# Performance work log

Measured on AMD Instinct MI355X. Metric: run time of the kernel, lower is better.

## Reference

```python
"""One layer of a hybrid bidirectional encoder trunk applied to two request batches with shared weights.

Layer (sandwich norm, parallel head groups):
  h   = RMSNorm_pre_mix(x)
  u   = h @ W_in  -> columns split into [attn q|k|v (3*512) | hgrn q (512) | f_fwd (512) | f_bwd (512) | i (512) | out gate (512)]
  A   = LongNet-style dilated sliding-window attention, 8 heads x 64, partial rotary (first 16 dims),
        branches (window, dilation) = (128,1), (512,4), (2048,16), centred, merged by softmax denominators
  G   = bidirectional HGRN2 (4 heads, key/forget expansion 128, value 128), chunkwise, two directions summed,
        per-head RMSNorm and SiLU output gate
  x   = x + RMSNorm_post_mix(concat(A, G) @ W_out)
  x   = x + RMSNorm_post_ffn(SwiGLU(RMSNorm_pre_ffn(x)))
Inputs:  x_prompt (BATCH, SEQ, D_MODEL), x_sample (DEC_BATCH, DEC_SEQ, D_MODEL), weights.
Outputs: (y_prompt (BATCH, SEQ, D_MODEL), y_sample (DEC_BATCH, DEC_SEQ, D_MODEL)).
"""
import jax, jax.numpy as jnp
from jax import lax
import numpy as np

D_MODEL = 1024
BATCH = 2
SEQ = 16384
DEPTH = 1
DEC_BATCH = 8
DEC_SEQ = 4096

MIX_WIDTH = D_MODEL
ATT_HEADS = 8
ATT_HEAD_DIM = 64
ATT_WIDTH = ATT_HEADS * ATT_HEAD_DIM
DILATED_BRANCHES = ((128, 1), (512, 4), (2048, 16))
ATT_BLOCK = 64
ROT_DIM = ATT_HEAD_DIM // 4
ROPE_THETA = 500000.0
HG_HEADS = 4
HG_DK = 128
HG_DV = 128
HG_WIDTH = HG_HEADS * HG_DV
HG_CHUNK = 64
IN_WIDTH = 3 * ATT_WIDTH + 5 * HG_WIDTH
D_FF = ((8 * D_MODEL // 3 + 255) // 256) * 256
NORM_EPS = 1e-6
NEG_FILL = -1e30


def rmsnorm(x, g):
    x32 = x.astype(jnp.float32)
    y = x32 * lax.rsqrt(jnp.mean(x32 * x32, axis=-1, keepdims=True) + NORM_EPS)
    return (y * g.astype(jnp.float32)).astype(x.dtype)


def partial_rope(t, pos):
    t32 = t.astype(jnp.float32)
    inv_freq = ROPE_THETA ** (-jnp.arange(0, ROT_DIM, 2, dtype=jnp.float32) / ROT_DIM)
    ang = pos[:, None] * inv_freq[None, :]
    cos = jnp.cos(ang)[None, :, None, :]
    sin = jnp.sin(ang)[None, :, None, :]
    half = ROT_DIM // 2
    x1 = t32[..., :half]
    x2 = t32[..., half:ROT_DIM]
    rot = jnp.concatenate([x1 * cos - x2 * sin, x2 * cos + x1 * sin, t32[..., ROT_DIM:]], axis=-1)
    return rot


def dilated_branch(q, k, v, window, dil):
    """Centred dilated window: query p attends to p + j*dil, |j| <= window/(2*dil).
    q,k,v: (B, S, H, D) float32. Returns normalised output (B,S,H,D) and log-denominator (B,S,H)."""
    B, S, H, D = q.shape
    L = S // dil
    half = window // (2 * dil)
    assert half <= ATT_BLOCK
    nb = -(-L // ATT_BLOCK)
    Lp = nb * ATT_BLOCK

    def to_sub(t):
        return t.reshape(B, L, dil, H, D).transpose(0, 2, 1, 3, 4)

    qs = jnp.pad(to_sub(q), ((0, 0), (0, 0), (0, Lp - L), (0, 0), (0, 0)))
    qs = qs.reshape(B, dil, nb, ATT_BLOCK, H, D)

    def band(t):
        tp = jnp.pad(to_sub(t), ((0, 0), (0, 0), (ATT_BLOCK, Lp - L + ATT_BLOCK), (0, 0), (0, 0)))
        tp = tp.reshape(B, dil, nb + 2, ATT_BLOCK, H, D)
        return jnp.concatenate([tp[:, :, :-2], tp[:, :, 1:-1], tp[:, :, 2:]], axis=3)

    kb = band(k)
    vb = band(v)
    qi = jnp.arange(ATT_BLOCK)[:, None]
    kj = jnp.arange(3 * ATT_BLOCK)[None, :]
    in_band = jnp.abs(kj - ATT_BLOCK - qi) <= half
    j_abs = jnp.arange(nb)[:, None, None] * ATT_BLOCK - ATT_BLOCK + kj[None]
    mask = in_band[None] & (j_abs >= 0) & (j_abs < L)

    s = jnp.einsum('bgnqhd,bgnkhd->bgnhqk', qs, kb) * (D ** -0.5)
    s = jnp.where(mask[None, None, :, None], s, NEG_FILL)
    m = jnp.max(s, axis=-1, keepdims=True)
    p = jnp.exp(s - m)
    l = jnp.sum(p, axis=-1)
    o = jnp.einsum('bgnhqk,bgnkhd->bgnqhd', p, vb) / l.transpose(0, 1, 2, 4, 3)[..., None]
    lse = (m[..., 0] + jnp.log(l)).transpose(0, 1, 2, 4, 3)
    o = o.reshape(B, dil, Lp, H, D)[:, :, :L].transpose(0, 2, 1, 3, 4).reshape(B, S, H, D)
    lse = lse.reshape(B, dil, Lp, H)[:, :, :L].transpose(0, 2, 1, 3).reshape(B, S, H)
    return o, lse


def dilated_attention(q, k, v):
    outs = []
    lses = []
    for window, dil in DILATED_BRANCHES:
        o, lse = dilated_branch(q, k, v, window, dil)
        outs.append(o)
        lses.append(lse)
    w = jax.nn.softmax(jnp.stack(lses, axis=0), axis=0)
    out = w[0][..., None] * outs[0]
    for b in range(1, len(outs)):
        out = out + w[b][..., None] * outs[b]
    return out


def hgrn2_chunk_scan(q, k, v, logf):
    """S_t = diag(f_t) S_{t-1} + k_t outer v_t (k_t = 1 - f_t), o_t = S_t^T q_t; chunkwise.
    q,k,logf: (B,S,H,DK); v: (B,S,H,DV), float32. Returns (B,S,H,DV)."""
    B, S, H, DK = q.shape
    DV = v.shape[-1]
    N = S // HG_CHUNK

    def chunks(t):
        return t.reshape(B, N, HG_CHUNK, H, t.shape[-1]).transpose(1, 0, 3, 2, 4)

    tril = jnp.tril(jnp.ones((HG_CHUNK, HG_CHUNK), dtype=bool))[:, :, None]

    def step(state, xs):
        qc, kc, vc, gc = xs
        b = jnp.cumsum(gc, axis=2)
        o_inter = jnp.einsum('bhck,bhkv->bhcv', qc * jnp.exp(b), state)
        diff = b[:, :, :, None, :] - b[:, :, None, :, :]
        decay = jnp.where(tril, jnp.exp(jnp.minimum(diff, 0.0)), 0.0)
        a = jnp.einsum('bhtk,bhsk,bhtsk->bhts', qc, kc, decay)
        o = o_inter + jnp.einsum('bhts,bhsv->bhtv', a, vc)
        b_last = b[:, :, -1:, :]
        new_state = jnp.exp(b_last[:, :, 0, :])[..., None] * state + jnp.einsum(
            'bhck,bhcv->bhkv', kc * jnp.exp(b_last - b), vc)
        return new_state, o

    init = jnp.zeros((B, H, DK, DV), jnp.float32)
    _, o = lax.scan(step, init, (chunks(q), chunks(k), chunks(v), chunks(logf)))
    return o.transpose(1, 0, 3, 2, 4).reshape(B, S, H, DV)


def hgrn2_bidirectional(q_raw, i_raw, zf_fwd, zf_bwd, lb_f, lb_b, g_norm, gate):
    B, S, _ = q_raw.shape
    q = jax.nn.silu(q_raw.astype(jnp.float32)).reshape(B, S, HG_HEADS, HG_DK)
    v = i_raw.astype(jnp.float32).reshape(B, S, HG_HEADS, HG_DV)

    def gates(z, lb):
        f = lb + (1.0 - lb) * jax.nn.sigmoid(z.astype(jnp.float32))
        return (1.0 - f).reshape(B, S, HG_HEADS, HG_DK), jnp.log(f).reshape(B, S, HG_HEADS, HG_DK)

    k_f, g_f = gates(zf_fwd, lb_f)
    o_f = hgrn2_chunk_scan(q, k_f, v, g_f)
    k_b, g_b = gates(zf_bwd, lb_b)
    flip = lambda t: jnp.flip(t, axis=1)
    o_b = flip(hgrn2_chunk_scan(flip(q), flip(k_b), flip(v), flip(g_b)))
    o = o_f + o_b
    o = o * lax.rsqrt(jnp.mean(o * o, axis=-1, keepdims=True) + NORM_EPS) * g_norm.astype(jnp.float32)
    o = o * jax.nn.silu(gate.astype(jnp.float32)).reshape(B, S, HG_HEADS, HG_DV)
    return o.reshape(B, S, HG_WIDTH)


def trunk(x, w_in, w_out, lb_fwd, lb_bwd, g_hgrn_norm, g_pre_mix, g_post_mix,
          g_pre_ffn, g_post_ffn, w_gate, w_up, w_down):
    B, S, _ = x.shape
    pos = jnp.arange(S, dtype=jnp.float32)
    lb_all_f = jnp.cumsum(jax.nn.softmax(lb_fwd.astype(jnp.float32), axis=0), axis=0)
    lb_all_b = jnp.cumsum(jax.nn.softmax(lb_bwd.astype(jnp.float32), axis=0), axis=0)
    for layer in range(DEPTH):
        h = rmsnorm(x, g_pre_mix[layer])
        u = h @ w_in[layer]
        offs = np.cumsum([0, ATT_WIDTH, ATT_WIDTH, ATT_WIDTH, HG_WIDTH, HG_WIDTH, HG_WIDTH, HG_WIDTH, HG_WIDTH])
        q_a, k_a, v_a, q_h, zf_f, zf_b, i_h, g_h = [u[..., int(offs[j]):int(offs[j + 1])] for j in range(8)]
        qa = partial_rope(q_a.reshape(B, S, ATT_HEADS, ATT_HEAD_DIM), pos)
        ka = partial_rope(k_a.reshape(B, S, ATT_HEADS, ATT_HEAD_DIM), pos)
        va = v_a.reshape(B, S, ATT_HEADS, ATT_HEAD_DIM).astype(jnp.float32)
        att = dilated_attention(qa, ka, va).reshape(B, S, ATT_WIDTH)
        hg = hgrn2_bidirectional(q_h, i_h, zf_f, zf_b, lb_all_f[layer], lb_all_b[layer],
                                 g_hgrn_norm[layer], g_h)
        mix = jnp.concatenate([att, hg], axis=-1).astype(x.dtype) @ w_out[layer]
        x = x + rmsnorm(mix, g_post_mix[layer])
        h = rmsnorm(x, g_pre_ffn[layer])
        ff = (jax.nn.silu(h @ w_gate[layer]) * (h @ w_up[layer])) @ w_down[layer]
        x = x + rmsnorm(ff, g_post_ffn[layer])
    return x


def setup_inputs(seed: int = 0) -> dict:
    key = jax.random.key(seed)
    ks = jax.random.split(key, 16)
    f32 = jnp.float32

    def nrm(k, shape, scale):
        return jax.random.normal(k, shape, f32) * scale

    def gain(k, shape):
        return 1.0 + 0.05 * jax.random.normal(k, shape, f32)

    return {
        "x_prompt": nrm(ks[0], (BATCH, SEQ, D_MODEL), 1.0),
        "x_sample": nrm(ks[1], (DEC_BATCH, DEC_SEQ, D_MODEL), 1.0),
        "w_in": nrm(ks[2], (DEPTH, D_MODEL, IN_WIDTH), D_MODEL ** -0.5),
        "w_out": nrm(ks[3], (DEPTH, MIX_WIDTH, D_MODEL), MIX_WIDTH ** -0.5),
        "lb_fwd": nrm(ks[4], (DEPTH + 1, HG_WIDTH), 0.5),
        "lb_bwd": nrm(ks[5], (DEPTH + 1, HG_WIDTH), 0.5),
        "g_hgrn_norm": gain(ks[6], (DEPTH, HG_DV)),
        "g_pre_mix": gain(ks[7], (DEPTH, D_MODEL)),
        "g_post_mix": gain(ks[8], (DEPTH, D_MODEL)),
        "g_pre_ffn": gain(ks[9], (DEPTH, D_MODEL)),
        "g_post_ffn": gain(ks[10], (DEPTH, D_MODEL)),
        "w_gate": nrm(ks[11], (DEPTH, D_MODEL, D_FF), D_MODEL ** -0.5),
        "w_up": nrm(ks[12], (DEPTH, D_MODEL, D_FF), D_MODEL ** -0.5),
        "w_down": nrm(ks[13], (DEPTH, D_FF, D_MODEL), D_FF ** -0.5),
    }


def reference(x_prompt, x_sample, w_in, w_out, lb_fwd, lb_bwd, g_hgrn_norm, g_pre_mix,
              g_post_mix, g_pre_ffn, g_post_ffn, w_gate, w_up, w_down):
    y_prompt = trunk(x_prompt, w_in, w_out, lb_fwd, lb_bwd, g_hgrn_norm, g_pre_mix, g_post_mix,
                     g_pre_ffn, g_post_ffn, w_gate, w_up, w_down)
    y_sample = trunk(x_sample, w_in, w_out, lb_fwd, lb_bwd, g_hgrn_norm, g_pre_mix, g_post_mix,
                     g_pre_ffn, g_post_ffn, w_gate, w_up, w_down)
    return (y_prompt, y_sample)
```

## Files before the change

### kernel.hip

```cpp
#include <hip/hip_runtime.h>
#include <hip/hip_cooperative_groups.h>
#include <cstdio>
#include <cstdint>
namespace cg = cooperative_groups;
namespace pg8 {
#define PG8_LAS __attribute__((address_space(3)))
typedef unsigned short bf16_t;
typedef short bf16x8 __attribute__((ext_vector_type(8)));
typedef float f32x4 __attribute__((ext_vector_type(4)));
typedef unsigned u32x4 __attribute__((ext_vector_type(4)));
constexpr int BM = 256, BK = 64, HALF = 128, HTB = HALF * BK * 2  , STAGE_BYTES = 8 * HTB, NXCD = 8, WGM = 8;

__host__ __device__ __forceinline__ int lds_byte(int r, int c) { const int st = (r >> 4) * 2 + (c >> 5), rr = r & 15, cc = c & 31, ob = rr * 64 + cc * 2; return st * 1024 + (ob ^ (((ob >> 9) & 1) << 5)); }
__host__ __device__ __forceinline__ void stage_rc(int b, int& R, int& C) { const int st = b / 1024, sb = b % 1024, swz = sb ^ (((sb >> 9) & 1) << 5); R = (st >> 1) * 16 + swz / 64; C = (st & 1) * 32 + (swz % 64) / 2; }
__host__ __device__ __forceinline__ int perm32(int rho) { const int n = rho >> 4, i = rho & 15; return 8 * (i >> 2) + 4 * n + (i & 3); }

struct Unit { int pm, pn; };
struct Gemm { const bf16_t* A; const bf16_t* Bt; int M, N, K; };

struct StaticOrder {
    int nM, nN, nwg, G, c;
    __host__ __device__ void init(int M, int N, int G_, int c_) { nM = M / BM; nN = N / BM; nwg = nM * nN; G = G_; c = c_; }
    __host__ __device__ bool next(int i, Unit& u) const {
        const long L = (long)i * G + c; if (L >= nwg) return false;
        int wgid = (int)L; { const int q = nwg / NXCD, r = nwg % NXCD, xcd = wgid % NXCD, off = wgid / NXCD; wgid = (xcd < r ? xcd * (q + 1) : r * (q + 1) + (xcd - r) * q) + off; }
        const int nig = WGM * nN, gid = wgid / nig, fm = gid * WGM, gsz = (nM - fm) < WGM ? (nM - fm) : WGM;
        u.pm = fm + ((wgid % nig) % gsz); u.pn = (wgid % nig) / gsz; return true;
    }
    __device__ __forceinline__ void a_ready(const Unit&) const {}
    __device__ __forceinline__ void done(const Unit&) const {}
};

typedef __bf16 bf16x2_t __attribute__((ext_vector_type(2)));
typedef float f32x2_t __attribute__((ext_vector_type(2)));
__device__ __forceinline__ unsigned cvt_pk_bf16(float lo, float hi) { f32x2_t v = {lo, hi}; bf16x2_t b = __builtin_convertvector(v, bf16x2_t); return __builtin_bit_cast(unsigned, b); }
typedef float f32x2 __attribute__((ext_vector_type(2)));
template <class Epi, class Sched, bool ALIGN_EPI = false, bool SP2 = false>
__device__ __forceinline__ void gemm_phase(PG8_LAS unsigned char* lds, const Gemm g, const Sched& S, const Epi& E) {
    const int tid = threadIdx.x, wid = __builtin_amdgcn_readfirstlane(tid >> 6), lane = tid & 63, wr = wid >> 2, wc = wid & 3, fr = lane & 15, fq = lane >> 4;
    const int K = g.K, nt = K / BK;
    unsigned voffA[2], voffB[2];
#pragma unroll
    for (int i = 0; i < 2; ++i) { int R, C; stage_rc(tid * 16 + i * 8192, R, C); const int Rb = Epi::PERM ? ((R & ~31) + perm32(R & 31)) : R;
        voffA[i] = (unsigned)(R * K + C) * 2u; voffB[i] = (unsigned)(Rb * K + C) * 2u; }
    const size_t kstep = (size_t)(BK * 2);
    const size_t hstep = (size_t)HALF * K * 2;
    const size_t tstep = 2 * hstep;
    const unsigned ldsw = (unsigned)wid * 1024u;
    const int aoff = lds_byte(wr * 64 + fr, fq * 8), boff = lds_byte(wc * 32 + fr, fq * 8);
#define PG8_SA(b, h) (((b) * 2 + (h)) * HTB)
#define PG8_SB(b, h) ((4 + (b) * 2 + (h)) * HTB)
#define PG8_STAGE(bufoff, gbase, voff) do { _Pragma("unroll") for (int _i = 0; _i < 2; ++_i) \
        __builtin_amdgcn_global_load_lds((const unsigned*)((const char*)(gbase) + (voff)[_i]), (PG8_LAS unsigned*)(lds + (bufoff) + ldsw + _i * 8192), 16, 0, 0); } while (0)
#define PG8_LDA(dst, b, h) do { _Pragma("unroll") for (int m = 0; m < 4; ++m) _Pragma("unroll") for (int k = 0; k < 2; ++k) dst[m][k] = *(const PG8_LAS bf16x8*)(lds + PG8_SA(b, h) + aoff + m * 2048 + k * 1024); } while (0)
// ... 101 lines not shown

#define LAS __attribute__((address_space(3)))
typedef unsigned short bf16_t;
using pg8::f32x4; using pg8::u32x4; using pg8::Unit; using pg8::cvt_pk_bf16;
typedef float f32x2v __attribute__((ext_vector_type(2)));
typedef unsigned u32x2v __attribute__((ext_vector_type(2)));

constexpr int T_ = 65536, DM = 1024, NIN = 4096, DFF = 2816, ROWS_P = 32768;
constexpr size_t MiB = 1u << 20;
constexpr float EPS = 1e-6f;
constexpr int LDS_BYTES = 147456;
constexpr size_t DO_XN = 0, DO_MIXIN = 0, DO_WIN = 128 * MiB, DO_ROPE = 136 * MiB, DO_WOUT = 137 * MiB;
constexpr size_t WS_U = 0;
constexpr size_t WS_MIX = 0;
constexpr size_t WS_WGU = 128 * MiB, WS_WDN = 139 * MiB, WS_SS1 = 145 * MiB, WS_SS2 = 149 * MiB, WS_HFF = 160 * MiB;
constexpr int UC_QA = 0, UC_KA = 512, UC_VA = 1024, UC_QH = 1536, UC_ZF = 2048, UC_ZB = 2560, UC_IH = 3072, UC_GH = 3584;

__device__ __forceinline__ float bf2f(unsigned short h) { return __uint_as_float((unsigned)h << 16); }
__device__ __forceinline__ unsigned short f2bf(float f) { unsigned u = __float_as_uint(f); return (unsigned short)((u + 0x7fffu + ((u >> 16) & 1u)) >> 16); }
__device__ __forceinline__ unsigned pk2(float lo, float hi) { return cvt_pk_bf16(lo, hi); }
__device__ __forceinline__ float silu_f(float x) { return x * __builtin_amdgcn_rcpf(1.f + __expf(-x)); }
__device__ __forceinline__ float sigmoid_f(float x) { return __builtin_amdgcn_rcpf(1.f + __expf(-x)); }
__device__ __forceinline__ int row_pos(int row) { return row < ROWS_P ? (row & 16383) : (row & 4095); }
__device__ __forceinline__ int row_S(int row) { return row < ROWS_P ? 16384 : 4096; }
__device__ __forceinline__ float wave_sum(float v) {
#pragma unroll
    for (int o = 1; o < 64; o <<= 1) v += __shfl_xor(v, o);
    return v;
}
__device__ __forceinline__ float wave_max(float v) {
#pragma unroll
// ... 58 lines not shown
            else XB_SPIN(xb_ld(&bar[XB_TOPGEN]) == tg, bar);
            __builtin_amdgcn_fence(__ATOMIC_ACQUIRE, "agent");
            xb_add(&bar[XB_XGEN(b.x)], 1u);
            asm volatile("s_waitcnt vmcnt(0)" ::: "memory");
        } else {
            XB_SPIN(xb_ld(&bar[XB_XGEN(b.x)]) == gen, bar);
            __builtin_amdgcn_fence(__ATOMIC_ACQUIRE, "agent");
            asm volatile("s_waitcnt vmcnt(0)" ::: "memory");
        }
    }
    __syncthreads();
}

struct EpiU {
    static constexpr bool PERM = true, AFTER_DRAIN = false;
    bf16_t* U; const float* rope;
    __device__ __forceinline__ void operator()(const f32x4 (&acc)[2][2][4][2], const Unit& u, int wr, int wc, int fr, int fq) const {
        const int row0 = u.pm * 256 + wr * 64 + fr, col0 = u.pn * 256 + wc * 32 + 8 * fq;
        const bool rope_tile = (u.pn < 4) && ((wc & 1) == 0);
        const float sc = (u.pn < 2) ? 0.125f : 1.0f;
        const float sgn = (fq == 0) ? -1.f : 1.f;
#pragma unroll
        for (int ai = 0; ai < 2; ++ai)
#pragma unroll
            for (int m = 0; m < 4; ++m) {
                const int row = row0 + ai * 128 + m * 16;
                bf16_t* rowp = U + (size_t)row * NIN + col0;
                f32x4 r0 = {1.f, 0.f, 1.f, 0.f}, r1 = r0, r2 = r0, r3 = r0;
                if (rope_tile) { const f32x4* rp = (const f32x4*)(rope + (size_t)row_pos(row) * 16); r0 = rp[0]; r1 = rp[1]; r2 = rp[2]; r3 = rp[3]; }
#pragma unroll
                for (int bj = 0; bj < 2; ++bj) {
                    f32x4 v0 = acc[ai][bj][m][0], v1 = acc[ai][bj][m][1];
                    if (rope_tile) {
                        f32x4 p0, p1;
#pragma unroll
                        for (int j = 0; j < 4; ++j) { p0[j] = __shfl_xor(v0[j], 16); p1[j] = __shfl_xor(v1[j], 16); }
                        if (fq < 2) {
                            v0[0] = v0[0] * r0[0] + sgn * p0[0] * r0[1]; v0[1] = v0[1] * r0[2] + sgn * p0[1] * r0[3];
                            v0[2] = v0[2] * r1[0] + sgn * p0[2] * r1[1]; v0[3] = v0[3] * r1[2] + sgn * p0[3] * r1[3];
                            v1[0] = v1[0] * r2[0] + sgn * p1[0] * r2[1]; v1[1] = v1[1] * r2[2] + sgn * p1[1] * r2[3];
                            v1[2] = v1[2] * r3[0] + sgn * p1[2] * r3[1]; v1[3] = v1[3] * r3[2] + sgn * p1[3] * r3[3];
                        }
                    }
                    v0 = v0 * sc; v1 = v1 * sc;
                    u32x4 w; w.x = cvt_pk_bf16(v0[0], v0[1]); w.y = cvt_pk_bf16(v0[2], v0[3]); w.z = cvt_pk_bf16(v1[0], v1[1]); w.w = cvt_pk_bf16(v1[2], v1[3]);
                    *(u32x4*)(rowp + bj * 128) = w;
                }
            }
    }
};
struct EpiRowSS {
    static constexpr bool PERM = true, AFTER_DRAIN = false;
    bf16_t* O; float* SS;
    __device__ __forceinline__ void operator()(const f32x4 (&acc)[2][2][4][2], const Unit& u, int wr, int wc, int fr, int fq) const {
        const int row0 = u.pm * 256 + wr * 64 + fr, col0 = u.pn * 256 + wc * 32 + 8 * fq;
#pragma unroll
        for (int ai = 0; ai < 2; ++ai)
#pragma unroll
            for (int m = 0; m < 4; ++m) {
                const int row = row0 + ai * 128 + m * 16;
                bf16_t* rowp = O + (size_t)row * DM + col0;
// ... 80 lines not shown
            for (int j = 0; j < 4; ++j) v[k][j] = xr[64 * j]; }
#pragma unroll
        for (int k = 0; k < 4; ++k) { s[k] = 0.f;
#pragma unroll
            for (int j = 0; j < 4; ++j) s[k] += (v[k][j][0] * v[k][j][0] + v[k][j][1] * v[k][j][1]) + (v[k][j][2] * v[k][j][2] + v[k][j][3] * v[k][j][3]); }
#pragma unroll
        for (int k = 0; k < 4; ++k) {
            const float rstd = rsqrtf(wave_sum(s[k]) * (1.f / DM) + EPS);
            u32x2v* o8 = (u32x2v*)(XN + (size_t)(m0 + k) * DM) + lane;
#pragma unroll
            for (int j = 0; j < 4; ++j) { u32x2v w; w.x = cvt_pk_bf16(v[k][j][0] * rstd, v[k][j][1] * rstd); w.y = cvt_pk_bf16(v[k][j][2] * rstd, v[k][j][3] * rstd); o8[64 * j] = w; }
        }
    }
}

__device__ __forceinline__ void attn_simple(const bf16_t* U, bf16_t* MIXIN, int gw, int ngw, int lane) {
    for (int item = gw; item < T_ * 8; item += ngw) {
        const int row = item >> 3, h = item & 7;
        const int pos = row_pos(row), S = row_S(row), base = row - pos;
        float q[64];
        { const u32x4* qp = (const u32x4*)(U + (size_t)row * NIN + UC_QA + h * 64);
#pragma unroll
          for (int c = 0; c < 8; ++c) { const u32x4 w = qp[c];
              q[8 * c + 0] = __uint_as_float(w.x << 16); q[8 * c + 1] = __uint_as_float(w.x & 0xffff0000u);
              q[8 * c + 2] = __uint_as_float(w.y << 16); q[8 * c + 3] = __uint_as_float(w.y & 0xffff0000u);
              q[8 * c + 4] = __uint_as_float(w.z << 16); q[8 * c + 5] = __uint_as_float(w.z & 0xffff0000u);
              q[8 * c + 6] = __uint_as_float(w.w << 16); q[8 * c + 7] = __uint_as_float(w.w & 0xffff0000u); } }
        float s[9];
#pragma unroll
        for (int b = 0; b < 3; ++b)
#pragma unroll
            for (int r = 0; r < 3; ++r) {
                const int dil = 1 << (2 * b), j = -64 + 64 * r + lane, kp = pos + j * dil;
                const bool valid = (r < 2 || lane == 0) && kp >= 0 && kp < S;
                float d = -1e30f;
                if (valid) {
                    const u32x4* kq = (const u32x4*)(U + (size_t)(base + kp) * NIN + UC_KA + h * 64);
                    float a = 0.f;
#pragma unroll
                    for (int c = 0; c < 8; ++c) { const u32x4 w = kq[c];
                        a += q[8 * c + 0] * __uint_as_float(w.x << 16) + q[8 * c + 1] * __uint_as_float(w.x & 0xffff0000u)
                           + q[8 * c + 2] * __uint_as_float(w.y << 16) + q[8 * c + 3] * __uint_as_float(w.y & 0xffff0000u)
                           + q[8 * c + 4] * __uint_as_float(w.z << 16) + q[8 * c + 5] * __uint_as_float(w.z & 0xffff0000u)
                           + q[8 * c + 6] * __uint_as_float(w.w << 16) + q[8 * c + 7] * __uint_as_float(w.w & 0xffff0000u); }
                    d = a;
                }
                s[b * 3 + r] = d;
            }
        float mx = s[0];
#pragma unroll
        for (int i = 1; i < 9; ++i) mx = fmaxf(mx, s[i]);
        mx = wave_max(mx);
        float l = 0.f;
#pragma unroll
        for (int i = 0; i < 9; ++i) { s[i] = __expf(s[i] - mx); l += s[i]; }
        l = wave_sum(l);
        float o = 0.f;
        const bf16_t* vbase = U + UC_VA + h * 64 + lane;
#pragma unroll
        for (int b = 0; b < 3; ++b)
#pragma unroll
            for (int r = 0; r < 3; ++r) {
                const int dil = 1 << (2 * b), cnt = (r < 2) ? 64 : 1;
                for (int jj = 0; jj < cnt; ++jj) {
                    const float pj = __shfl(s[b * 3 + r], jj);
                    const int kp = pos + (-64 + 64 * r + jj) * dil;
                    if (kp >= 0 && kp < S) o += pj * bf2f(vbase[(size_t)(base + kp) * NIN]);
                }
            }
        MIXIN[(size_t)row * DM + h * 64 + lane] = f2bf(o / l);
    }
}

namespace at {
typedef short bf16x8 __attribute__((ext_vector_type(8)));
typedef short s16x4 __attribute__((ext_vector_type(4)));
constexpr int OS = 65;
constexpr int L_OUT = 0, L_L = 256 * OS * 4, L_VS = L_L + 1024, VS_STRIDE = 144, VS_WAVE = 32 * VS_STRIDE, L_END = L_VS + 8 * VS_WAVE;
static_assert(L_END <= LDS_BYTES, "attention LDS map");

__device__ __forceinline__ void wave_tile(const bf16_t* U, LAS unsigned char* lds, int w, int lane, int base, int S, int P0, int h, int idx) {
    const int n = lane & 15, quad = lane >> 4;
    const int br = idx >> 4, sub = idx & 15;
    const int dsh = 2 * br, dil = 1 << dsh;
    const int r = br == 0 ? 0 : (br == 1 ? (sub & 3) : sub);
    const int mt = br == 0 ? sub : (br == 1 ? (sub >> 2) : 0);
    const int Lsub = S >> dsh, m0 = (P0 >> dsh) + 16 * mt;
    const bf16_t* Ub = U + (size_t)base * NIN + h * 64;
    bf16x8 qf[2];
    { const bf16_t* qp = Ub + (size_t)((m0 + n) * dil + r) * NIN + UC_QA + 8 * quad; qf[0] = *(const bf16x8*)qp; qf[1] = *(const bf16x8*)(qp + 32); }
    bf16x8 kf[9][2];
#pragma unroll
    for (int kt = 0; kt < 9; ++kt) {
        int mk = m0 - 64 + 16 * kt + n; mk = mk < 0 ? 0 : (mk >= Lsub ? Lsub - 1 : mk);
        const bf16_t* kp = Ub + (size_t)(mk * dil + r) * NIN + UC_KA + 8 * quad; kf[kt][0] = *(const bf16x8*)kp; kf[kt][1] = *(const bf16x8*)(kp + 32);
    }
    u32x4 vr[5][4];
#pragma unroll
    for (int t = 0; t < 5; ++t)
#pragma unroll
        for (int e = 0; e < 4; ++e) {
            const int id = lane + 64 * e, rho = id >> 3, ch = id & 7;
            int mk = m0 - 64 + 32 * t + rho; mk = mk < 0 ? 0 : (mk >= Lsub ? Lsub - 1 : mk);
            vr[t][e] = *(const u32x4*)(Ub + (size_t)(mk * dil + r) * NIN + UC_VA + 8 * ch);
        }
    unsigned pk[10][2];
    float lsum = 0.f;
#pragma unroll
    for (int kt = 0; kt < 9; ++kt) {
        f32x4 sc = {0.f, 0.f, 0.f, 0.f};
        sc = __builtin_amdgcn_mfma_f32_16x16x32_bf16(kf[kt][0], qf[0], sc, 0, 0, 0);
        sc = __builtin_amdgcn_mfma_f32_16x16x32_bf16(kf[kt][1], qf[1], sc, 0, 0, 0);
        float pv[4];
#pragma unroll
        for (int j = 0; j < 4; ++j) {
            const int ko = 16 * kt + 4 * quad + j, mk = m0 - 64 + ko;
            const bool valid = (ko >= n) && (ko <= n + 128) && (mk >= 0) && (mk < Lsub);
            const float e = __expf(fminf(sc[j], 80.f));
            pv[j] = valid ? e : 0.f; lsum += pv[j];
// ... 9 lines not shown
#pragma unroll
    for (int t = 0; t < 5; ++t) {
#pragma unroll
        for (int e = 0; e < 4; ++e) { const int id = lane + 64 * e, rho = id >> 3, ch = id & 7; *(LAS u32x4*)(vs + rho * VS_STRIDE + ch * 16) = vr[t][e]; }
        bf16x8 pf; { u32x4 pw = {pk[2 * t][0], pk[2 * t][1], pk[2 * t + 1][0], pk[2 * t + 1][1]}; pf = __builtin_bit_cast(bf16x8, pw); }
#pragma unroll
        for (int dt = 0; dt < 4; ++dt) {
            const int q = (lane & 15) >> 2, pp = lane & 3;
            const s16x4 lo = __builtin_amdgcn_ds_read_tr16_b64_v4i16((LAS s16x4*)(vs + (4 * quad + q) * VS_STRIDE + (16 * dt + 4 * pp) * 2));
            const s16x4 hi = __builtin_amdgcn_ds_read_tr16_b64_v4i16((LAS s16x4*)(vs + (16 + 4 * quad + q) * VS_STRIDE + (16 * dt + 4 * pp) * 2));
            const bf16x8 vf = {lo[0], lo[1], lo[2], lo[3], hi[0], hi[1], hi[2], hi[3]};
            ot[dt] = __builtin_amdgcn_mfma_f32_16x16x32_bf16(vf, pf, ot[dt], 0, 0, 0);
        }
    }
    const int posl = ((m0 + n) * dil + r) - P0;
    LAS float* op = (LAS float*)(lds + L_OUT) + posl * OS + 4 * quad;
    LAS float* lp = (LAS float*)(lds + L_L) + posl;
    if (br == 0) {
#pragma unroll
        for (int dt = 0; dt < 4; ++dt)
#pragma unroll
            for (int j = 0; j < 4; ++j) op[16 * dt + j] = ot[dt][j];
        if (quad == 0) *lp = lsum;
    } else {
        float old[16];
#pragma unroll
        for (int dt = 0; dt < 4; ++dt)
#pragma unroll
            for (int j = 0; j < 4; ++j) old[4 * dt + j] = op[16 * dt + j];
        const float lo = *lp;
#pragma unroll
        for (int dt = 0; dt < 4; ++dt)
#pragma unroll
            for (int j = 0; j < 4; ++j) op[16 * dt + j] = old[4 * dt + j] + ot[dt][j];
        if (quad == 0) *lp = lo + lsum;
    }
}

__device__ __forceinline__ void attn_phase(const bf16_t* U, bf16_t* MIXIN, LAS unsigned char* lds, int blk, int G) {
    const int tid = otid(), lane = tid & 63, w = __builtin_amdgcn_readfirstlane(tid >> 6);
    __syncthreads();
    for (int u = blk; u < 2048; u += G) {
        int grp = u >> 3, h = u & 7;
        if (G == 256) { const int x = u & 7, j = (u >> 3) & 31, e8 = u >> 8; h = j & 7; grp = 32 * x + 4 * e8 + (j >> 3); }
        const int row0 = grp * 256;
        const int base = row0 < ROWS_P ? (row0 & ~16383) : (ROWS_P + ((row0 - ROWS_P) & ~4095)), S = row0 < ROWS_P ? 16384 : 4096, P0 = row0 - base;
        for (int br = 0; br < 3; ++br) {
            wave_tile(U, lds, w, lane, base, S, P0, h, 16 * br + w);
            wave_tile(U, lds, w, lane, base, S, P0, h, 16 * br + w + 8);
            __syncthreads();
        }
        {
            const int pos = tid >> 1, half = tid & 1;
            const LAS float* op = (const LAS float*)(lds + L_OUT) + pos * OS + 32 * half;
            const float inv = 1.f / ((const LAS float*)(lds + L_L))[pos];
            unsigned wv[16];
#pragma unroll
            for (int d = 0; d < 16; ++d) wv[d] = cvt_pk_bf16(op[2 * d] * inv, op[2 * d + 1] * inv);
            u32x4* gp = (u32x4*)(MIXIN + (size_t)(row0 + pos) * DM + h * 64 + 32 * half);
#pragma unroll
            for (int c = 0; c < 4; ++c) gp[c] = (u32x4){wv[4 * c], wv[4 * c + 1], wv[4 * c + 2], wv[4 * c + 3]};
        }
        __syncthreads();
    }
}
}

__device__ __forceinline__ void hgrn_simple(const Params& p, const bf16_t* U, bf16_t* MIXIN, LAS unsigned char* lds, int blk, int nblk) {
    LAS f32x2v* fqb = (LAS f32x2v*)lds;
    LAS float* po = (LAS float*)(lds + 2048);
    const int tid = threadIdx.x, vcol = tid & 127, kq = tid >> 7;
    for (int item = blk; item < 40; item += nblk) {
        const int sb = item >> 2, hh = item & 3;
        const int base = sb < 2 ? sb * 16384 : ROWS_P + (sb - 2) * 4096, S = sb < 2 ? 16384 : 4096;
        for (int dir = 1; dir >= 0; --dir) {
            const float* lbr = dir ? p.lb_bwd : p.lb_fwd;
            float lb = 0.f;
            if (tid < 128) { const int c = hh * 128 + tid; lb = 1.f / (1.f + __expf(lbr[512 + c] - lbr[c])); }
            const int zcol = (dir ? UC_ZB : UC_ZF) + hh * 128;
            float St[32];
#pragma unroll
            for (int k = 0; k < 32; ++k) St[k] = 0.f;
            int buf = 0;
            __syncthreads();
            for (int i = 0; i < S; ++i) {
                const int t = dir ? (S - 1 - i) : i;
                const size_t ro = (size_t)(base + t) * NIN;
                if (tid < 128) { const float z = bf2f(U[ro + zcol + tid]), qr = bf2f(U[ro + UC_QH + hh * 128 + tid]);
                    const float f = lb + (1.f - lb) * sigmoid_f(z); fqb[buf * 128 + tid] = (f32x2v){f, silu_f(qr)}; }
                const float v = bf2f(U[ro + UC_IH + hh * 128 + vcol]);
                __syncthreads();
                if (kq == 0 && i > 0) {
                    const LAS float* pp = po + (buf ^ 1) * 512 + vcol; const float o = (pp[0] + pp[128]) + (pp[256] + pp[384]);
                    const int tp = dir ? (S - i) : (i - 1);
                    const size_t mo = (size_t)(base + tp) * DM + 512 + hh * 128 + vcol;
                    if (dir) MIXIN[mo] = f2bf(o); else MIXIN[mo] = f2bf(o + bf2f(MIXIN[mo]));
                }
                float part = 0.f;
#pragma unroll
                for (int kk = 0; kk < 32; ++kk) { const f32x2v fq = fqb[buf * 128 + kq * 32 + kk]; St[kk] = fq.x * St[kk] + (1.f - fq.x) * v; part += fq.y * St[kk]; }
                po[buf * 512 + kq * 128 + vcol] = part;
                buf ^= 1;
            }
            __syncthreads();
            if (kq == 0) {
                const LAS float* pp = po + (buf ^ 1) * 512 + vcol; const float o = (pp[0] + pp[128]) + (pp[256] + pp[384]);
                const int tp = dir ? 0 : (S - 1);
                const size_t mo = (size_t)(base + tp) * DM + 512 + hh * 128 + vcol;
                if (dir) MIXIN[mo] = f2bf(o); else MIXIN[mo] = f2bf(o + bf2f(MIXIN[mo]));
            }
        }
    }
}


namespace hg {
typedef short bf16x8 __attribute__((ext_vector_type(8)));
constexpr int SEG = 1024, NCH = 16, NITEM = 512;
constexpr int RS = 272, TS = 144;
constexpr int L_QT = 0, L_QR = 17408, L_KR = 34816, L_K0 = 52224, L_Q4 = 56576, L_KT = 60928, L_VT = 79360, L_ST = 97792, L_AB = 132608, L_TOT = 141824, L_BV = 143872, L_END = 144384;
static_assert(L_END <= LDS_BYTES, "hgrn LDS map");
constexpr size_t DO_STATE = 140 * MiB, DO_DEC = 172 * MiB, DO_OB = 176 * MiB, DO_INIT = 240 * MiB;

__device__ __forceinline__ int phys_row(int g, int dir, int lt) { return dir ? (g * SEG + SEG - 1 - lt) : (g * SEG + lt); }
__device__ __forceinline__ unsigned short bf1(float x) { __bf16 b = (__bf16)x; return __builtin_bit_cast(unsigned short, b); }
__device__ __forceinline__ bf16x8 ldfrag(LAS unsigned char* lds, int off, int stride, int row0, int kel, int lane) {
    return *(const LAS bf16x8*)(lds + off + (row0 + (lane & 15)) * stride + (kel + 8 * (lane >> 4)) * 2);
}
template <bool FULL>
__device__ __forceinline__ void load_raw(const bf16_t* U, int g, int dir, int ch, int i, int zcol, int qcol, int vcol, unsigned short (&rz)[16], unsigned short (&rq)[16], unsigned short (&rv)[16]) {
#pragma unroll
    for (int r = 0; r < 16; ++r) {
        const bf16_t* pr = U + (size_t)phys_row(g, dir, 64 * ch + 16 * i + r) * NIN;
        rz[r] = pr[zcol]; if (FULL) rq[r] = pr[qcol]; rv[r] = pr[vcol];
    }
}
template <bool FULL>
__device__ __forceinline__ void prep(LAS unsigned char* lds, int i, int c, float lb, const unsigned short (&rz)[16], const unsigned short (&rq)[16], const unsigned short (&rv)[16], float& bdec) {
    float f[16], e1[16], qs[16];
    float run = 1.f;
#pragma unroll
    for (int r = 0; r < 16; ++r) {
        const float fr = lb + (1.f - lb) * sigmoid_f(bf2f(rz[r]));
        f[r] = fr; run *= fr; e1[r] = run;
        if (FULL) qs[r] = silu_f(bf2f(rq[r])); else qs[r] = 0.f;
    }
    ((LAS float*)(lds + L_TOT))[i * 128 + c] = run;
    {
// ... 169 lines not shown
        __syncthreads();
        HG_ST_WRITE();
    }
#undef HG_ST_WRITE
}
}

__device__ __forceinline__ void hg_finalize(const Params& p, const bf16_t* U, bf16_t* MIXIN, int blk, int G, int wave, int lane) {
    const float gn0 = p.g_hgrn[2 * lane], gn1 = p.g_hgrn[2 * lane + 1];
    const bf16_t* OB = (const bf16_t*)((const unsigned char*)p.out + hg::DO_OB);
    const int gw = blk * 8 + wave, ngw = G * 8;
    for (int row = gw; row < T_; row += ngw) {
#pragma unroll
        for (int hh = 0; hh < 4; ++hh) {
            unsigned* mp = (unsigned*)(MIXIN + (size_t)row * DM + 512 + hh * 128) + lane;
            const unsigned w = *mp, gw2 = *((const unsigned*)(U + (size_t)row * NIN + UC_GH + hh * 128) + lane);
            const unsigned wb = *((const unsigned*)(OB + (size_t)row * 512 + hh * 128) + lane);
            const float o0 = __uint_as_float(w << 16) + __uint_as_float(wb << 16), o1 = __uint_as_float(w & 0xffff0000u) + __uint_as_float(wb & 0xffff0000u);
            const float g0 = __uint_as_float(gw2 << 16), g1 = __uint_as_float(gw2 & 0xffff0000u);
            const float rs = rsqrtf(wave_sum(o0 * o0 + o1 * o1) * (1.f / 128.f) + EPS);
            *mp = cvt_pk_bf16(o0 * rs * gn0 * silu_f(g0), o1 * rs * gn1 * silu_f(g1));
        }
    }
}

__device__ __forceinline__ void p6_rows(const Params& p, LAS unsigned char* lds, int gw, int ngw, int wave, int lane) {
    bf16_t* WGU = (bf16_t*)(p.ws + WS_WGU); bf16_t* WDN = (bf16_t*)(p.ws + WS_WDN);
    LAS float* scr = (LAS float*)(lds + wave * 16384);
    constexpr int I_G = 16 * 88, I_D = 44 * 32;
    for (int it = gw; it < 2 * I_G + I_D; it += ngw) {
        if (it < I_G) transpose_item(p.w_gate, DFF, 64 * (it / 88), 32 * (it % 88), p.g_pre_ffn, WGU, DM, RowGU{0}, scr, lane);
// ... 83 lines not shown
    const int G = gridDim.x, blk = blockIdx.x;
    const int gw = blk * 8 + wave, ngw = G * 8;
    unsigned char* dob = (unsigned char*)p.out;
    bf16_t* U = (bf16_t*)(p.ws + WS_U);
    bf16_t* MIXIN = (bf16_t*)(dob + DO_MIXIN);

    volatile LAS unsigned* bst = (volatile LAS unsigned*)(lds + LDS_BYTES - 16);
    if (tid < 2) bst[tid] = 0u;
    if (blk == 0) for (int i2 = tid; i2 < 3456; i2 += 512) __hip_atomic_store(g_bar + i2, 0u, __ATOMIC_RELAXED, __HIP_MEMORY_SCOPE_AGENT);
    p0_prologue(p, lds, gw, ngw, wave, lane);
    GSYNC();
    const XcdBarrier xbar = xcd_barrier_post(g_bar, bst);
#define XSYNC() xcd_barrier(xbar)
    {
        pg8::Gemm g{(const bf16_t*)(dob + DO_XN), (const bf16_t*)(dob + DO_WIN), T_, NIN, DM}; pg8::StaticOrder S; S.init(T_, NIN, G, blk);
        EpiU E{U, (const float*)(dob + DO_ROPE)};
        pg8::gemm_phase<EpiU, pg8::StaticOrder, true, true>(lds, g, S, E);
    }
    XSYNC();
    for (int lin = blk; lin < hg::NITEM; lin += G) hg::pass1(p, U, lds, hg::item_of(lin, G));
    at::attn_phase(U, MIXIN, lds, blk, G);
    XSYNC();
    hg::scan(p, blk * 512 + tid, G * 512);
    XSYNC();
    for (int lin = blk; lin < hg::NITEM; lin += G) hg::pass2(p, U, MIXIN, lds, hg::item_of(lin, G));
    XSYNC();
    hg_finalize(p, U, MIXIN, blk, G, wave, lane);
    XSYNC();
    {
        pg8::Gemm g{MIXIN, (const bf16_t*)(dob + DO_WOUT), T_, DM, DM}; pg8::StaticOrder S; S.init(T_, DM, G, blk);
        EpiRowSS E{(bf16_t*)(p.ws + WS_MIX), (float*)(p.ws + WS_SS1)};
        pg8::gemm_phase<EpiRowSS, pg8::StaticOrder, true, true>(lds, g, S, E);
    }
    XSYNC();
    p6_rows(p, lds, gw, ngw, wave, lane);
    XSYNC();
// ... 39 lines not shown
```

Measured before the change: 2.769 ms.

## Store attention Q/K/V in per-head dilation-permuted layout for contiguous window loads

```diff
diff --git a/kernel.hip b/kernel.hip
--- a/kernel.hip
+++ b/kernel.hip
@@ -37,7 +37,8 @@
 typedef float f32x2 __attribute__((ext_vector_type(2)));
 template <class Epi, class Sched, bool ALIGN_EPI = false, bool SP2 = false>
 __device__ __forceinline__ void gemm_phase(PG8_LAS unsigned char* lds, const Gemm g, const Sched& S, const Epi& E) {
-    const int tid = threadIdx.x, wid = __builtin_amdgcn_readfirstlane(tid >> 6), lane = tid & 63, wr = wid >> 2, wc = wid & 3, fr = lane & 15, fq = lane >> 4;
+    int tid; asm volatile("v_mov_b32 %0, %1" : "=v"(tid) : "v"((int)threadIdx.x));
+    const int wid = __builtin_amdgcn_readfirstlane(tid >> 6), lane = tid & 63, wr = wid >> 2, wc = wid & 3, fr = lane & 15, fq = lane >> 4;
     const int K = g.K, nt = K / BK;
     unsigned voffA[2], voffB[2];
 #pragma unroll
@@ -169,7 +170,13 @@
 constexpr size_t WS_U = 0;
 constexpr size_t WS_MIX = 0;
 constexpr size_t WS_WGU = 128 * MiB, WS_WDN = 139 * MiB, WS_SS1 = 145 * MiB, WS_SS2 = 149 * MiB, WS_HFF = 160 * MiB;
-constexpr int UC_QA = 0, UC_KA = 512, UC_VA = 1024, UC_QH = 1536, UC_ZF = 2048, UC_ZB = 2560, UC_IH = 3072, UC_GH = 3584;
+constexpr int UP = 2560;
+constexpr int UC_QH = 0, UC_ZF = 512, UC_ZB = 1024, UC_IH = 1536, UC_GH = 2048;
+constexpr size_t WS_QB = 320 * MiB, WS_KB = 384 * MiB, WS_VB = 448 * MiB;
+__device__ __forceinline__ int perm_row(int row) {
+    if (row < ROWS_P) { const int pos = row & 16383; return (row & ~16383) + ((pos & 15) << 10) + (pos >> 4); }
+    const int pos = row & 4095; return (row & ~4095) + ((pos & 15) << 8) + (pos >> 4);
+}
 
 __device__ __forceinline__ float bf2f(unsigned short h) { return __uint_as_float((unsigned)h << 16); }
 __device__ __forceinline__ unsigned short f2bf(float f) { unsigned u = __float_as_uint(f); return (unsigned short)((u + 0x7fffu + ((u >> 16) & 1u)) >> 16); }
@@ -258,9 +265,10 @@
 
 struct EpiU {
     static constexpr bool PERM = true, AFTER_DRAIN = false;
-    bf16_t* U; const float* rope;
+    bf16_t* UH; bf16_t* XB; const float* rope;
     __device__ __forceinline__ void operator()(const f32x4 (&acc)[2][2][4][2], const Unit& u, int wr, int wc, int fr, int fq) const {
-        const int row0 = u.pm * 256 + wr * 64 + fr, col0 = u.pn * 256 + wc * 32 + 8 * fq;
+        const int row0 = u.pm * 256 + wr * 64 + fr;
+        const bool attn = u.pn < 6;
         const bool rope_tile = (u.pn < 4) && ((wc & 1) == 0);
         const float sc = (u.pn < 2) ? 0.125f : 1.0f;
         const float sgn = (fq == 0) ? -1.f : 1.f;
@@ -269,9 +277,9 @@
 #pragma unroll
             for (int m = 0; m < 4; ++m) {
                 const int row = row0 + ai * 128 + m * 16;
-                bf16_t* rowp = U + (size_t)row * NIN + col0;
                 f32x4 r0 = {1.f, 0.f, 1.f, 0.f}, r1 = r0, r2 = r0, r3 = r0;
                 if (rope_tile) { const f32x4* rp = (const f32x4*)(rope + (size_t)row_pos(row) * 16); r0 = rp[0]; r1 = rp[1]; r2 = rp[2]; r3 = rp[3]; }
+                const size_t prow = attn ? (size_t)perm_row(row) : 0;
 #pragma unroll
                 for (int bj = 0; bj < 2; ++bj) {
                     f32x4 v0 = acc[ai][bj][m][0], v1 = acc[ai][bj][m][1];
@@ -288,7 +296,12 @@
                     }
                     v0 = v0 * sc; v1 = v1 * sc;
                     u32x4 w; w.x = cvt_pk_bf16(v0[0], v0[1]); w.y = cvt_pk_bf16(v0[2], v0[3]); w.z = cvt_pk_bf16(v1[0], v1[1]); w.w = cvt_pk_bf16(v1[2], v1[3]);
-                    *(u32x4*)(rowp + bj * 128) = w;
+                    bf16_t* dst;
+                    if (attn) {
+                        const int cs = (u.pn & 1) * 256 + bj * 128 + wc * 32 + 8 * fq;
+                        dst = XB + (size_t)(u.pn >> 1) * ((size_t)T_ * 512) + ((size_t)(cs >> 6) * T_ + prow) * 64 + (cs & 63);
+                    } else dst = UH + (size_t)row * UP + (u.pn * 256 - 1536) + bj * 128 + wc * 32 + 8 * fq;
+                    *(u32x4*)dst = w;
                 }
             }
     }
@@ -399,86 +412,32 @@
     }
 }
 
-__device__ __forceinline__ void attn_simple(const bf16_t* U, bf16_t* MIXIN, int gw, int ngw, int lane) {
-    for (int item = gw; item < T_ * 8; item += ngw) {
-        const int row = item >> 3, h = item & 7;
-        const int pos = row_pos(row), S = row_S(row), base = row - pos;
-        float q[64];
-        { const u32x4* qp = (const u32x4*)(U + (size_t)row * NIN + UC_QA + h * 64);
-#pragma unroll
-          for (int c = 0; c < 8; ++c) { const u32x4 w = qp[c];
-              q[8 * c + 0] = __uint_as_float(w.x << 16); q[8 * c + 1] = __uint_as_float(w.x & 0xffff0000u);
-              q[8 * c + 2] = __uint_as_float(w.y << 16); q[8 * c + 3] = __uint_as_float(w.y & 0xffff0000u);
-              q[8 * c + 4] = __uint_as_float(w.z << 16); q[8 * c + 5] = __uint_as_float(w.z & 0xffff0000u);
-              q[8 * c + 6] = __uint_as_float(w.w << 16); q[8 * c + 7] = __uint_as_float(w.w & 0xffff0000u); } }
-        float s[9];
-#pragma unroll
-        for (int b = 0; b < 3; ++b)
-#pragma unroll
-            for (int r = 0; r < 3; ++r) {
-                const int dil = 1 << (2 * b), j = -64 + 64 * r + lane, kp = pos + j * dil;
-                const bool valid = (r < 2 || lane == 0) && kp >= 0 && kp < S;
-                float d = -1e30f;
-                if (valid) {
-                    const u32x4* kq = (const u32x4*)(U + (size_t)(base + kp) * NIN + UC_KA + h * 64);
-                    float a = 0.f;
-#pragma unroll
-                    for (int c = 0; c < 8; ++c) { const u32x4 w = kq[c];
-                        a += q[8 * c + 0] * __uint_as_float(w.x << 16) + q[8 * c + 1] * __uint_as_float(w.x & 0xffff0000u)
-                           + q[8 * c + 2] * __uint_as_float(w.y << 16) + q[8 * c + 3] * __uint_as_float(w.y & 0xffff0000u)
-                           + q[8 * c + 4] * __uint_as_float(w.z << 16) + q[8 * c + 5] * __uint_as_float(w.z & 0xffff0000u)
-                           + q[8 * c + 6] * __uint_as_float(w.w << 16) + q[8 * c + 7] * __uint_as_float(w.w & 0xffff0000u); }
-                    d = a;
-                }
-                s[b * 3 + r] = d;
-            }
-        float mx = s[0];
-#pragma unroll
-        for (int i = 1; i < 9; ++i) mx = fmaxf(mx, s[i]);
-        mx = wave_max(mx);
-        float l = 0.f;
-#pragma unroll
-        for (int i = 0; i < 9; ++i) { s[i] = __expf(s[i] - mx); l += s[i]; }
-        l = wave_sum(l);
-        float o = 0.f;
-        const bf16_t* vbase = U + UC_VA + h * 64 + lane;
-#pragma unroll
-        for (int b = 0; b < 3; ++b)
-#pragma unroll
-            for (int r = 0; r < 3; ++r) {
-                const int dil = 1 << (2 * b), cnt = (r < 2) ? 64 : 1;
-                for (int jj = 0; jj < cnt; ++jj) {
-                    const float pj = __shfl(s[b * 3 + r], jj);
-                    const int kp = pos + (-64 + 64 * r + jj) * dil;
-                    if (kp >= 0 && kp < S) o += pj * bf2f(vbase[(size_t)(base + kp) * NIN]);
-                }
-            }
-        MIXIN[(size_t)row * DM + h * 64 + lane] = f2bf(o / l);
-    }
-}
-
 namespace at {
 typedef short bf16x8 __attribute__((ext_vector_type(8)));
 typedef short s16x4 __attribute__((ext_vector_type(4)));
-constexpr int OS = 65;
-constexpr int L_OUT = 0, L_L = 256 * OS * 4, L_VS = L_L + 1024, VS_STRIDE = 144, VS_WAVE = 32 * VS_STRIDE, L_END = L_VS + 8 * VS_WAVE;
+constexpr int OS = 68;
+constexpr int L_OUT = 0, L_L = 272 * OS * 4, L_VS = L_L + 1024, VS_STRIDE = 144, VS_WAVE = 32 * VS_STRIDE, L_END = L_VS + 8 * VS_WAVE;
 static_assert(L_END <= LDS_BYTES, "attention LDS map");
 
-__device__ __forceinline__ void wave_tile(const bf16_t* U, LAS unsigned char* lds, int w, int lane, int base, int S, int P0, int h, int idx) {
+__device__ __forceinline__ void wave_tile(const bf16_t* XBp, LAS unsigned char* lds, int w, int lane, int base, int S, int P0, int h, int idx) {
     const int n = lane & 15, quad = lane >> 4;
     const int br = idx >> 4, sub = idx & 15;
     const int dsh = 2 * br, dil = 1 << dsh;
     const int r = br == 0 ? 0 : (br == 1 ? (sub & 3) : sub);
     const int mt = br == 0 ? sub : (br == 1 ? (sub >> 2) : 0);
     const int Lsub = S >> dsh, m0 = (P0 >> dsh) + 16 * mt;
-    const bf16_t* Ub = U + (size_t)base * NIN + h * 64;
+    const bf16_t* Qb = XBp + ((size_t)h * T_ + base) * 64;
+    const bf16_t* Kb = Qb + (size_t)T_ * 512, * Vb = Kb + (size_t)T_ * 512;
+    const int sh16 = (S == 16384) ? 10 : 8;
+#define AT_ROW(pos) ((((pos) & 15) << sh16) + ((pos) >> 4))
     bf16x8 qf[2];
-    { const bf16_t* qp = Ub + (size_t)((m0 + n) * dil + r) * NIN + UC_QA + 8 * quad; qf[0] = *(const bf16x8*)qp; qf[1] = *(const bf16x8*)(qp + 32); }
+    { const int pq = (m0 + n) * dil + r; const bf16_t* qp = Qb + (size_t)AT_ROW(pq) * 64 + 8 * quad; qf[0] = *(const bf16x8*)qp; qf[1] = *(const bf16x8*)(qp + 32); }
     bf16x8 kf[9][2];
 #pragma unroll
     for (int kt = 0; kt < 9; ++kt) {
         int mk = m0 - 64 + 16 * kt + n; mk = mk < 0 ? 0 : (mk >= Lsub ? Lsub - 1 : mk);
-        const bf16_t* kp = Ub + (size_t)(mk * dil + r) * NIN + UC_KA + 8 * quad; kf[kt][0] = *(const bf16x8*)kp; kf[kt][1] = *(const bf16x8*)(kp + 32);
+        const int pk = mk * dil + r;
+        const bf16_t* kp = Kb + (size_t)AT_ROW(pk) * 64 + 8 * quad; kf[kt][0] = *(const bf16x8*)kp; kf[kt][1] = *(const bf16x8*)(kp + 32);
     }
     u32x4 vr[5][4];
 #pragma unroll
@@ -487,7 +446,8 @@
         for (int e = 0; e < 4; ++e) {
             const int id = lane + 64 * e, rho = id >> 3, ch = id & 7;
             int mk = m0 - 64 + 32 * t + rho; mk = mk < 0 ? 0 : (mk >= Lsub ? Lsub - 1 : mk);
-            vr[t][e] = *(const u32x4*)(Ub + (size_t)(mk * dil + r) * NIN + UC_VA + 8 * ch);
+            const int pv = mk * dil + r;
+            vr[t][e] = *(const u32x4*)(Vb + (size_t)AT_ROW(pv) * 64 + 8 * ch);
         }
     unsigned pk[10][2];
     float lsum = 0.f;
@@ -527,30 +487,23 @@
         }
     }
     const int posl = ((m0 + n) * dil + r) - P0;
-    LAS float* op = (LAS float*)(lds + L_OUT) + posl * OS + 4 * quad;
+    LAS float* op = (LAS float*)(lds + L_OUT) + (posl + (posl >> 4)) * OS + 4 * quad;
     LAS float* lp = (LAS float*)(lds + L_L) + posl;
     if (br == 0) {
 #pragma unroll
-        for (int dt = 0; dt < 4; ++dt)
-#pragma unroll
-            for (int j = 0; j < 4; ++j) op[16 * dt + j] = ot[dt][j];
+        for (int dt = 0; dt < 4; ++dt) *(LAS f32x4*)(op + 16 * dt) = ot[dt];
         if (quad == 0) *lp = lsum;
     } else {
-        float old[16];
-#pragma unroll
-        for (int dt = 0; dt < 4; ++dt)
-#pragma unroll
-            for (int j = 0; j < 4; ++j) old[4 * dt + j] = op[16 * dt + j];
+        f32x4 old[4];
+#pragma unroll
+        for (int dt = 0; dt < 4; ++dt) old[dt] = *(const LAS f32x4*)(op + 16 * dt);
         const float lo = *lp;
 #pragma unroll
-        for (int dt = 0; dt < 4; ++dt)
-#pragma unroll
-            for (int j = 0; j < 4; ++j) op[16 * dt + j] = old[4 * dt + j] + ot[dt][j];
+        for (int dt = 0; dt < 4; ++dt) *(LAS f32x4*)(op + 16 * dt) = old[dt] + ot[dt];
         if (quad == 0) *lp = lo + lsum;
     }
 }
-
-__device__ __forceinline__ void attn_phase(const bf16_t* U, bf16_t* MIXIN, LAS unsigned char* lds, int blk, int G) {
+__device__ __forceinline__ void attn_phase(const bf16_t* XBp, bf16_t* MIXIN, LAS unsigned char* lds, int blk, int G) {
     const int tid = otid(), lane = tid & 63, w = __builtin_amdgcn_readfirstlane(tid >> 6);
     __syncthreads();
     for (int u = blk; u < 2048; u += G) {
@@ -559,13 +512,13 @@
         const int row0 = grp * 256;
         const int base = row0 < ROWS_P ? (row0 & ~16383) : (ROWS_P + ((row0 - ROWS_P) & ~4095)), S = row0 < ROWS_P ? 16384 : 4096, P0 = row0 - base;
         for (int br = 0; br < 3; ++br) {
-            wave_tile(U, lds, w, lane, base, S, P0, h, 16 * br + w);
-            wave_tile(U, lds, w, lane, base, S, P0, h, 16 * br + w + 8);
+            wave_tile(XBp, lds, w, lane, base, S, P0, h, 16 * br + w);
+            wave_tile(XBp, lds, w, lane, base, S, P0, h, 16 * br + w + 8);
             __syncthreads();
         }
         {
             const int pos = tid >> 1, half = tid & 1;
-            const LAS float* op = (const LAS float*)(lds + L_OUT) + pos * OS + 32 * half;
+            const LAS float* op = (const LAS float*)(lds + L_OUT) + (pos + (pos >> 4)) * OS + 32 * half;
             const float inv = 1.f / ((const LAS float*)(lds + L_L))[pos];
             unsigned wv[16];
 #pragma unroll
@@ -578,54 +531,6 @@
     }
 }
 }
-
-__device__ __forceinline__ void hgrn_simple(const Params& p, const bf16_t* U, bf16_t* MIXIN, LAS unsigned char* lds, int blk, int nblk) {
-    LAS f32x2v* fqb = (LAS f32x2v*)lds;
-    LAS float* po = (LAS float*)(lds + 2048);
-    const int tid = threadIdx.x, vcol = tid & 127, kq = tid >> 7;
-    for (int item = blk; item < 40; item += nblk) {
-        const int sb = item >> 2, hh = item & 3;
-        const int base = sb < 2 ? sb * 16384 : ROWS_P + (sb - 2) * 4096, S = sb < 2 ? 16384 : 4096;
-        for (int dir = 1; dir >= 0; --dir) {
-            const float* lbr = dir ? p.lb_bwd : p.lb_fwd;
-            float lb = 0.f;
-            if (tid < 128) { const int c = hh * 128 + tid; lb = 1.f / (1.f + __expf(lbr[512 + c] - lbr[c])); }
-            const int zcol = (dir ? UC_ZB : UC_ZF) + hh * 128;
-            float St[32];
-#pragma unroll
-            for (int k = 0; k < 32; ++k) St[k] = 0.f;
-            int buf = 0;
-            __syncthreads();
-            for (int i = 0; i < S; ++i) {
-                const int t = dir ? (S - 1 - i) : i;
-                const size_t ro = (size_t)(base + t) * NIN;
-                if (tid < 128) { const float z = bf2f(U[ro + zcol + tid]), qr = bf2f(U[ro + UC_QH + hh * 128 + tid]);
-                    const float f = lb + (1.f - lb) * sigmoid_f(z); fqb[buf * 128 + tid] = (f32x2v){f, silu_f(qr)}; }
-                const float v = bf2f(U[ro + UC_IH + hh * 128 + vcol]);
-                __syncthreads();
-                if (kq == 0 && i > 0) {
-                    const LAS float* pp = po + (buf ^ 1) * 512 + vcol; const float o = (pp[0] + pp[128]) + (pp[256] + pp[384]);
-                    const int tp = dir ? (S - i) : (i - 1);
-                    const size_t mo = (size_t)(base + tp) * DM + 512 + hh * 128 + vcol;
-                    if (dir) MIXIN[mo] = f2bf(o); else MIXIN[mo] = f2bf(o + bf2f(MIXIN[mo]));
-                }
-                float part = 0.f;
-#pragma unroll
-                for (int kk = 0; kk < 32; ++kk) { const f32x2v fq = fqb[buf * 128 + kq * 32 + kk]; St[kk] = fq.x * St[kk] + (1.f - fq.x) * v; part += fq.y * St[kk]; }
-                po[buf * 512 + kq * 128 + vcol] = part;
-                buf ^= 1;
-            }
-            __syncthreads();
-            if (kq == 0) {
-                const LAS float* pp = po + (buf ^ 1) * 512 + vcol; const float o = (pp[0] + pp[128]) + (pp[256] + pp[384]);
-                const int tp = dir ? 0 : (S - 1);
-                const size_t mo = (size_t)(base + tp) * DM + 512 + hh * 128 + vcol;
-                if (dir) MIXIN[mo] = f2bf(o); else MIXIN[mo] = f2bf(o + bf2f(MIXIN[mo]));
-            }
-        }
-    }
-}
-
 
 namespace hg {
 typedef short bf16x8 __attribute__((ext_vector_type(8)));
@@ -644,7 +549,7 @@
 __device__ __forceinline__ void load_raw(const bf16_t* U, int g, int dir, int ch, int i, int zcol, int qcol, int vcol, unsigned short (&rz)[16], unsigned short (&rq)[16], unsigned short (&rv)[16]) {
 #pragma unroll
     for (int r = 0; r < 16; ++r) {
-        const bf16_t* pr = U + (size_t)phys_row(g, dir, 64 * ch + 16 * i + r) * NIN;
+        const bf16_t* pr = U + (size_t)phys_row(g, dir, 64 * ch + 16 * i + r) * UP;
         rz[r] = pr[zcol]; if (FULL) rq[r] = pr[qcol]; rv[r] = pr[vcol];
     }
 }
@@ -844,7 +749,7 @@
 #pragma unroll
         for (int hh = 0; hh < 4; ++hh) {
             unsigned* mp = (unsigned*)(MIXIN + (size_t)row * DM + 512 + hh * 128) + lane;
-            const unsigned w = *mp, gw2 = *((const unsigned*)(U + (size_t)row * NIN + UC_GH + hh * 128) + lane);
+            const unsigned w = *mp, gw2 = *((const unsigned*)(U + (size_t)row * UP + UC_GH + hh * 128) + lane);
             const unsigned wb = *((const unsigned*)(OB + (size_t)row * 512 + hh * 128) + lane);
             const float o0 = __uint_as_float(w << 16) + __uint_as_float(wb << 16), o1 = __uint_as_float(w & 0xffff0000u) + __uint_as_float(wb & 0xffff0000u);
             const float g0 = __uint_as_float(gw2 << 16), g1 = __uint_as_float(gw2 & 0xffff0000u);
@@ -958,12 +863,12 @@
 #define XSYNC() xcd_barrier(xbar)
     {
         pg8::Gemm g{(const bf16_t*)(dob + DO_XN), (const bf16_t*)(dob + DO_WIN), T_, NIN, DM}; pg8::StaticOrder S; S.init(T_, NIN, G, blk);
-        EpiU E{U, (const float*)(dob + DO_ROPE)};
+        EpiU E{U, (bf16_t*)(p.ws + WS_QB), (const float*)(dob + DO_ROPE)};
         pg8::gemm_phase<EpiU, pg8::StaticOrder, true, true>(lds, g, S, E);
     }
     XSYNC();
     for (int lin = blk; lin < hg::NITEM; lin += G) hg::pass1(p, U, lds, hg::item_of(lin, G));
-    at::attn_phase(U, MIXIN, lds, blk, G);
+    at::attn_phase((const bf16_t*)(p.ws + WS_QB), MIXIN, lds, blk, G);
     XSYNC();
     hg::scan(p, blk * 512 + tid, G * 512);
     XSYNC();
```

Measured after the change: 2.689 ms. 1.03x faster.
